# Kernel tuning notes

Measured on AMD Instinct MI355X. Metric: run time of the kernel, lower is better.

## Reference

```python
import jax, jax.numpy as jnp
from jax import lax
import numpy as np

D_MODEL = 1024
BATCH = 8
SEQ = 2048
DEPTH = 2
DEC_BATCH = 128
DEC_SEQ = 1
PAST_LEN = 16384

N_EVEN = (DEPTH + 1) // 2
N_ODD = DEPTH // 2
CONV_CH = D_MODEL // 2
CONV_K = 31
DN_HEAD_DIM = 128
DN_HEADS = (D_MODEL // 2) // DN_HEAD_DIM
DN_WIDTH = DN_HEADS * DN_HEAD_DIM
QKV_CH = 3 * DN_WIDTH
SC_K = 4
DN_CHUNK = 64
EVEN_IN = 3 * CONV_CH + QKV_CH + DN_WIDTH + 2 * DN_HEADS
EVEN_MIX = CONV_CH + DN_WIDTH
EVEN_SPLITS = (CONV_CH, 2 * CONV_CH, 3 * CONV_CH, 3 * CONV_CH + QKV_CH,
               3 * CONV_CH + QKV_CH + DN_WIDTH, 3 * CONV_CH + QKV_CH + DN_WIDTH + DN_HEADS)
POOL_WINDOWS = (2, 4, 8, 16)
POOL_WIDTH = D_MODEL
POOL_GROUP = POOL_WIDTH // len(POOL_WINDOWS)
POOL_BUF = max(POOL_WINDOWS) - 1
N_MEM = 256
XA_HEADS = 4
XA_HEAD_DIM = D_MODEL // XA_HEADS
XA_WIDTH = XA_HEADS * XA_HEAD_DIM
EPS = 1e-6


def rms_norm(x, g):
    xf = x.astype(jnp.float32)
    y = xf * lax.rsqrt(jnp.mean(xf * xf, axis=-1, keepdims=True) + EPS)
    return y.astype(x.dtype) * g.astype(x.dtype)


def layer_norm(x, g, b):
    xf = x.astype(jnp.float32)
    xc = xf - jnp.mean(xf, axis=-1, keepdims=True)
    y = xc * lax.rsqrt(jnp.mean(xc * xc, axis=-1, keepdims=True) + EPS)
    return y.astype(x.dtype) * g.astype(x.dtype) + b.astype(x.dtype)


def l2_normalize(x):
    return x * lax.rsqrt(jnp.sum(x * x, axis=-1, keepdims=True) + EPS)


def causal_depthwise_conv(x, buf, w):
    k_len, ch = w.shape
    xp = jnp.concatenate([buf.astype(x.dtype), x], axis=1)
    y = lax.conv_general_dilated(xp, w.astype(x.dtype)[:, None, :], window_strides=(1,), padding='VALID',
                                 dimension_numbers=('NWC', 'WIO', 'NWC'), feature_group_count=ch)
    return y, xp[:, xp.shape[1] - (k_len - 1):]


def gated_delta_chunked(q, k, v, g, beta, s0):
    b, t, h, dk = q.shape
    dv = v.shape[-1]
    c = DN_CHUNK
    n = t // c

    def blocks(a):
        return jnp.moveaxis(a.reshape((b, n, c, h) + a.shape[3:]), 3, 1)

    q, k, v, g, beta = blocks(q * dk ** -0.5), blocks(k), blocks(v), blocks(g), blocks(beta)
    gc = jnp.cumsum(g, axis=-1)
    incl = jnp.tril(jnp.ones((c, c), dtype=bool))
    strict = jnp.tril(jnp.ones((c, c), dtype=bool), -1)
    diff = gc[..., :, None] - gc[..., None, :]
    decay = jnp.where(incl, jnp.exp(jnp.where(incl, diff, 0.0)), 0.0)
    kb = k * beta[..., None]
    a_low = jnp.where(strict, jnp.einsum('bhnid,bhnjd->bhnij', kb, k) * decay, 0.0)
    rhs = jnp.concatenate([v * beta[..., None], kb * jnp.exp(gc)[..., None]], axis=-1)
    sol = lax.linalg.triangular_solve(a_low + jnp.eye(c, dtype=a_low.dtype), rhs, left_side=True,
                                      lower=True, unit_diagonal=True)
    u, w = sol[..., :dv], sol[..., dv:]
    qk = jnp.where(incl, jnp.einsum('bhnid,bhnjd->bhnij', q, k) * decay, 0.0)
    q_dec = q * jnp.exp(gc)[..., None]
    k_dec = k * jnp.exp(gc[..., -1:] - gc)[..., None]
    g_last = jnp.exp(gc[..., -1])

    def step(s, xs):
        u_n, w_n, qd_n, kd_n, qk_n, gl_n = xs
        v_new = u_n - jnp.einsum('bhcd,bhde->bhce', w_n, s)
        o_n = jnp.einsum('bhcd,bhde->bhce', qd_n, s) + jnp.einsum('bhcj,bhje->bhce', qk_n, v_new)
        s = s * gl_n[..., None, None] + jnp.einsum('bhcd,bhce->bhde', kd_n, v_new)
        return s, o_n

    xs = tuple(jnp.moveaxis(a, 2, 0) for a in (u, w, q_dec, k_dec, qk, g_last))
    s_fin, o = lax.scan(step, s0, xs)
    o = jnp.transpose(o, (1, 0, 3, 2, 4)).reshape(b, t, h, dv)
    return o, s_fin


def gated_delta_recurrent(q, k, v, g, beta, s0):
    q = q * q.shape[-1] ** -0.5

    def step(s, xs):
        q_t, k_t, v_t, g_t, b_t = xs
        s = s * jnp.exp(g_t)[..., None, None]
        v_new = (v_t - jnp.einsum('bhd,bhde->bhe', k_t, s)) * b_t[..., None]
        s = s + jnp.einsum('bhd,bhe->bhde', k_t, v_new)
        return s, jnp.einsum('bhd,bhde->bhe', q_t, s)

    xs = tuple(jnp.moveaxis(a, 1, 0) for a in (q, k, v, g, beta))
    s_fin, o = lax.scan(step, s0, xs)
    return jnp.moveaxis(o, 0, 1), s_fin


def even_mixer(h, conv_buf, qkv_buf, s0, w_in, dw_w, dw_b, ln_g, ln_b, sc_w, a_log, dt_bias, dn_g, w_out,
               recurrent):
    b, t, _ = h.shape
    p = h @ w_in
    glu_val, glu_gate, gate_a, qkv, z, beta_l, a_l = jnp.split(p, EVEN_SPLITS, axis=-1)
    c, conv_buf_new = causal_depthwise_conv(glu_val * jax.nn.sigmoid(glu_gate), conv_buf, dw_w)
    c = jax.nn.silu(layer_norm(c + dw_b.astype(c.dtype), ln_g, ln_b))
    a_out = c * jax.nn.silu(gate_a)
    qkv_c, qkv_buf_new = causal_depthwise_conv(qkv, qkv_buf, sc_w)
    qkv_c = jax.nn.silu(qkv_c).astype(jnp.float32).reshape(b, t, 3, DN_HEADS, DN_HEAD_DIM)
    q = l2_normalize(qkv_c[:, :, 0])
    k = l2_normalize(qkv_c[:, :, 1])
    v = qkv_c[:, :, 2]
    beta = jax.nn.sigmoid(beta_l.astype(jnp.float32))
    g = -jnp.exp(a_log.astype(jnp.float32)) * jax.nn.softplus(a_l.astype(jnp.float32) + dt_bias.astype(jnp.float32))
    delta = gated_delta_recurrent if recurrent else gated_delta_chunked
    o, s_new = delta(q, k, v, g, beta, s0.astype(jnp.float32))
    o = rms_norm(o, dn_g) * jax.nn.silu(z.astype(jnp.float32).reshape(b, t, DN_HEADS, DN_HEAD_DIM))
    b_out = o.reshape(b, t, DN_WIDTH).astype(h.dtype)
    y = jnp.concatenate([a_out, b_out], axis=-1) @ w_out
    return y, conv_buf_new, qkv_buf_new, s_new.astype(s0.dtype)


def causal_multiscale_pool(u, buf, start_pos):
    b, t, ch = u.shape
    up = jnp.concatenate([buf.astype(u.dtype), u], axis=1)
    cs = jnp.cumsum(up.astype(jnp.float32), axis=1)
    cs = jnp.concatenate([jnp.zeros((b, 1, ch), jnp.float32), cs], axis=1)
    pos = start_pos + jnp.arange(t)
    end = cs[:, POOL_BUF + 1:POOL_BUF + 1 + t]
    means = []
    for gi, win in enumerate(POOL_WINDOWS):
        sl = slice(gi * POOL_GROUP, (gi + 1) * POOL_GROUP)
        begin = cs[:, POOL_BUF + 1 - win:POOL_BUF + 1 - win + t, sl]
        cnt = jnp.minimum(pos + 1, win).astype(jnp.float32)
        means.append((end[..., sl] - begin) / cnt[None, :, None])
    pooled = jnp.concatenate(means, axis=-1) - u.astype(jnp.float32)
    return pooled.astype(u.dtype), up[:, up.shape[1] - POOL_BUF:]


def odd_mixer(h, pool_buf, w_in, w_pool, b_pool, scale, w_out, start_pos):
    b, t, _ = h.shape
    u, gate = jnp.split(h @ w_in, 2, axis=-1)
    pooled, buf_new = causal_multiscale_pool(u, pool_buf, start_pos)
    z = jnp.einsum('btgc,gcd->btgd', pooled.reshape(b, t, len(POOL_WINDOWS), POOL_GROUP), w_pool) + b_pool
    z = z.reshape(b, t, POOL_WIDTH) * scale * jax.nn.silu(gate)
    return z @ w_out, buf_new


def memory_cross_attention(h, mk, mv, wq, wo):
    b, t, _ = h.shape
    q = (h @ wq).reshape(b, t, XA_HEADS, XA_HEAD_DIM)
    s = jnp.einsum('bthd,bmhd->bhtm', q, mk.astype(q.dtype)).astype(jnp.float32) * XA_HEAD_DIM ** -0.5
    pr = jax.nn.softmax(s, axis=-1).astype(q.dtype)
    o = jnp.einsum('bhtm,bmhd->bthd', pr, mv.astype(q.dtype)).reshape(b, t, XA_WIDTH)
    return o @ wo


def trunk(x, conv_bufs, qkv_bufs, dn_states, pool_bufs, mem_k, mem_v, prm, start_pos, recurrent):
    new_conv, new_qkv, new_dn, new_pool = [], [], [], []
    for l in range(DEPTH):
        h = rms_norm(x, prm['norm_mix'][l])
        if l % 2 == 0:
            e = l // 2
            y, cb, qb, st = even_mixer(h, conv_bufs[e], qkv_bufs[e], dn_states[e], prm['w_in_even'][e],
                                       prm['dw_w'][e], prm['dw_b'][e], prm['ln_a_g'][e], prm['ln_a_b'][e],
                                       prm['sc_w'][e], prm['a_log'][e], prm['dt_bias'][e],
                                       prm['dn_norm_g'][e], prm['w_out_even'][e], recurrent)
            new_conv.append(cb)
            new_qkv.append(qb)
            new_dn.append(st)
        else:
            o = l // 2
            y, pb = odd_mixer(h, pool_bufs[o], prm['w_in_odd'][o], prm['w_pool'][o], prm['b_pool'][o],
                              prm['pool_scale'][o], prm['w_out_odd'][o], start_pos)
            new_pool.append(pb)
        x = x + y
        h = rms_norm(x, prm['norm_xattn'][l])
        x = x + memory_cross_attention(h, mem_k[l], mem_v[l], prm['w_xq'][l], prm['w_xo'][l])
    y = rms_norm(x, prm['norm_final'])
    return y, jnp.stack(new_conv), jnp.stack(new_qkv), jnp.stack(new_dn), jnp.stack(new_pool)


def setup_inputs(seed: int = 0) -> dict:
    key = jax.random.key(seed)
    ks = jax.random.split(key, 40)

    def nrm(k, shape, scale):
        return jax.random.normal(k, shape, jnp.float32) * scale

    dt = jnp.exp(jax.random.uniform(ks[20], (N_EVEN, DN_HEADS), jnp.float32, np.log(1e-3), np.log(1e-1)))
    return {
        'x_prompt': nrm(ks[0], (BATCH, SEQ, D_MODEL), 1.0),
        'x_sample': nrm(ks[1], (DEC_BATCH, DEC_SEQ, D_MODEL), 1.0),
        'state_conv_a': nrm(ks[2], (N_EVEN, DEC_BATCH, CONV_K - 1, CONV_CH), 0.5),
        'state_qkv_conv': nrm(ks[3], (N_EVEN, DEC_BATCH, SC_K - 1, QKV_CH), 1.0),
        'state_delta': nrm(ks[4], (N_EVEN, DEC_BATCH, DN_HEADS, DN_HEAD_DIM, DN_HEAD_DIM), 0.1),
        'state_pool': nrm(ks[5], (N_ODD, DEC_BATCH, POOL_BUF, POOL_WIDTH), 1.0),
        'cache_mem_k': nrm(ks[6], (DEPTH, DEC_BATCH, N_MEM, XA_HEADS, XA_HEAD_DIM), 1.0),
        'cache_mem_v': nrm(ks[7], (DEPTH, DEC_BATCH, N_MEM, XA_HEADS, XA_HEAD_DIM), 1.0),
        'mem_prompt': nrm(ks[8], (BATCH, N_MEM, D_MODEL), 1.0),
        'norm_mix': 1.0 + nrm(ks[9], (DEPTH, D_MODEL), 0.02),
# ... rest of the reference not shown
```

## Files before the change

kernel.hip:

```cpp
#include <hip/hip_runtime.h>
#include <hip/hip_cooperative_groups.h>
#include <cstdio>
namespace cg = cooperative_groups;

#define DI __device__ __forceinline__
typedef unsigned short bfr;
using bf16x8 = __attribute__((ext_vector_type(8))) short;
using f32x16 = __attribute__((ext_vector_type(16))) float;
typedef __bf16 bf2_t __attribute__((ext_vector_type(2)));
typedef float fl2_t __attribute__((ext_vector_type(2)));
typedef unsigned u32x4 __attribute__((ext_vector_type(4)));
#define MFMA32(a, b, c) __builtin_amdgcn_mfma_f32_32x32x16_bf16((a), (b), (c), 0, 0, 0)

constexpr int NROW = 16512;
constexpr int NPR = 16384;
constexpr int DM = 1024;
constexpr int EIN = 3592, EINP = 3584;
constexpr float EPSF = 1e-6f;

constexpr size_t O_Y = 0;
constexpr size_t O_CONVP = 16777216 + 131072;
constexpr size_t O_QKVP = O_CONVP + 122880;
constexpr size_t O_DELTAP = O_QKVP + 36864;
constexpr size_t O_POOLP = O_DELTAP + 524288;
// ... 583 lines not shown
#pragma unroll
    for (int ps = 0; ps < 8; ++ps) {
      const int i = tg + 8 * ps;
      const int tt = t0 - 30 + i;
      const float msk = (tt >= 0) ? 1.f : 0.f;
      float o8[8];
#pragma unroll
      for (int e = 0; e < 4; ++e) {
        o8[2 * e] = bflo(vv[ps][e]) * sigmoidf_(bflo(gg[ps][e])) * msk;
        o8[2 * e + 1] = bfhi(vv[ps][e]) * sigmoidf_(bfhi(gg[ps][e])) * msk;
      }
      if (i < 62) {
        float4 a0 = {o8[0], o8[1], o8[2], o8[3]}, a1 = {o8[4], o8[5], o8[6], o8[7]};
        *(float4*)(sm + i * 256 + c8 * 8) = a0;
        *(float4*)(sm + i * 256 + c8 * 8 + 4) = a1;
      }
    }
    __syncthreads();
  }
  float w[31];
#pragma unroll
  for (int j = 0; j < 31; ++j) w[j] = p.dw_w[j * 512 + c];
  const float bias = p.dw_b[c];
#pragma unroll 1
  for (int o = 0; o < 32; ++o) {
    float acc = bias;
#pragma unroll
    for (int j = 0; j < 31; ++j) acc += w[j] * sm[(o + j) * 256 + tid];
    p.CONV[((size_t)b * 2048 + t0 + o) * 512 + c] = acc;
  }
  if (tile == 63) {
#pragma unroll 1
    for (int j = 0; j < 30; ++j) p.out[O_CONVP + ((size_t)b * 30 + j) * 512 + c] = sm[(32 + j) * 256 + tid];
  }
  __syncthreads();
}

DI void conv_a_sample_item(const Params& p, int s) {
  const int tid = threadIdx.x;
  const size_t row = NPR + s;
#pragma unroll
  for (int cc = 0; cc < 2; ++cc) {
    int c = tid + cc * 256;
    float val = bf2f(p.PB[row * EINP + c]);
    float gate = bf2f(p.PB[row * EINP + 512 + c]);
    float gl = val * sigmoidf_(gate);
    float acc = p.dw_b[c] + p.dw_w[30 * 512 + c] * gl;
#pragma unroll 6
    for (int j = 0; j < 30; ++j) {
      float st = p.state_conv_a[((size_t)s * 30 + j) * 512 + c];
      acc += p.dw_w[j * 512 + c] * st;
      if (j >= 1) p.out[O_CONVS + ((size_t)s * 30 + j - 1) * 512 + c] = st;
    }
    p.out[O_CONVS + ((size_t)s * 30 + 29) * 512 + c] = gl;
    p.CONV[row * 512 + c] = acc;
  }
}

DI void phase_even_pw_conv(const Params& p, char* smem) {
  for (int it = blockIdx.x; it < 1024 + 128; it += gridDim.x) {
    if (it < 1024) conv_a_prompt_item(p, it, (float*)smem);
    else conv_a_sample_item(p, it - 1024);
  }
}
DI void phase_even_pw_qkv(const Params& p) {
  const int lane = threadIdx.x & 63, wid = threadIdx.x >> 6;
  for (int run = blockIdx.x * 4 + wid; run < NPR / 4; run += gridDim.x * 4) qkv_run4(p, run * 4, lane);
  for (int row = NPR + blockIdx.x * 4 + wid; row < NROW; row += gridDim.x * 4) qkv_token<false, false>(p, row, lane);
}
DI void phase_even_pointwise(const Params& p, char* smem) {
  phase_even_pw_conv(p, smem);
  phase_even_pw_qkv(p);
}

DI void chunk_prep(const Params& p, int item, char* smem) {
  const int tid = threadIdx.x, lane = tid & 63, wid = tid >> 6, r = lane & 31, hl = lane >> 5;
  const int n = item & 31, hh = (item >> 5) & 3, b = item >> 7;
  const size_t row0 = (size_t)b * 2048 + n * 64;
  float* gcs = (float*)smem;
  float* betas = gcs + 64;
  float* egs = betas + 64;
  float* kscale = egs + 64;
  bfr* qs = (bfr*)(smem + 1024);
  bfr* ks_ = qs + 64 * 136;
  float* Am = (float*)(smem + 1024 + 2 * 64 * 136 * 2);
  bfr* wsb = qs;
  if (tid < 64) {
    float beta = p.BG[(row0 + tid) * 8 + hh];
    float g = p.BG[(row0 + tid) * 8 + 4 + hh];
    float v = g;
#pragma unroll
    for (int off = 1; off < 64; off <<= 1) {
      float t = __shfl_up(v, off);
      if (lane >= off) v += t;
    }
    float gl = __shfl(v, 63);
    gcs[tid] = v;
    betas[tid] = beta;
    egs[tid] = __expf(v);
    kscale[tid] = __expf(gl - v);
    if (tid == 63) p.GL[item] = __expf(gl);
  }
#pragma unroll
  for (int i = 0; i < 8; ++i) {
    int idx = tid + i * 256, row = idx >> 5, c4 = idx & 31;
    float4 q = *(const float4*)(p.QKV + (row0 + row) * 1536 + hh * 128 + c4 * 4);
    float4 k = *(const float4*)(p.QKV + (row0 + row) * 1536 + 512 + hh * 128 + c4 * 4);
    uint2 qo, ko;
    qo.x = pack2(q.x, q.y); qo.y = pack2(q.z, q.w);
    ko.x = pack2(k.x, k.y); ko.y = pack2(k.z, k.w);
    *(uint2*)(qs + row * 136 + c4 * 4) = qo;
    *(uint2*)(ks_ + row * 136 + c4 * 4) = ko;
  }
  __syncthreads();
  {
    const int mi = wid >> 1, ni = wid & 1;
    f32x16 akk, aqk;
#pragma unroll
    for (int q = 0; q < 16; ++q) { akk[q] = 0.f; aqk[q] = 0.f; }
#pragma unroll
    for (int ks = 0; ks < 8; ++ks) {
      bf16x8 ka = *(const bf16x8*)(ks_ + (mi * 32 + r) * 136 + ks * 16 + hl * 8);
      bf16x8 qa = *(const bf16x8*)(qs + (mi * 32 + r) * 136 + ks * 16 + hl * 8);
      bf16x8 kb = *(const bf16x8*)(ks_ + (ni * 32 + r) * 136 + ks * 16 + hl * 8);
      akk = MFMA32(ka, kb, akk);
      aqk = MFMA32(qa, kb, aqk);
    }
    bfr* qkf = (bfr*)(p.QKF + (size_t)item * 512);
#pragma unroll
    for (int q = 0; q < 16; ++q) {
      int i = mi * 32 + crow(q, hl), j = ni * 32 + r;
      float dec = (i >= j) ? __expf(gcs[i] - gcs[j]) : 0.f;
      Am[i * 68 + j] = (i > j) ? akk[q] * betas[i] * dec : 0.f;
      float qv = (i >= j) ? aqk[q] * dec : 0.f;
      int ksj = j >> 4, jl = j & 15, h2 = (jl >> 2) & 1, jj = ((jl >> 3) << 2) | (jl & 3);
      qkf[((mi * 4 + ksj) * 64 + h2 * 32 + (i & 31)) * 8 + jj] = f2bf(qv);
    }
  }
  {
    uint4* QD = p.QD + (size_t)item * 1024;
#pragma unroll
    for (int i = 0; i < 4; ++i) {
      int idx = tid + i * 256, f = idx >> 6, ln = idx & 63, mt = f >> 3, ks = f & 7, m = ln & 31, h2 = ln >> 5;
      int ri = mt * 32 + m, d0 = ks * 16 + h2 * 4;
      float sc = egs[ri];
      const float* src = p.QKV + (row0 + ri) * 1536 + hh * 128 + d0;
      float4 a = *(const float4*)src, c = *(const float4*)(src + 8);
      uint4 o;
      o.x = pack2(a.x * sc, a.y * sc); o.y = pack2(a.z * sc, a.w * sc);
      o.z = pack2(c.x * sc, c.y * sc); o.w = pack2(c.z * sc, c.w * sc);
      QD[f * 64 + ln] = o;
    }
    uint4* KD = p.KD + (size_t)item * 1024;
#pragma unroll
    for (int i = 0; i < 4; ++i) {
      int idx = tid + i * 256, f = idx >> 6, ln = idx & 63, mt = f >> 2, ks = f & 3, m = ln & 31, h2 = ln >> 5;
      int d = mt * 32 + m;
      float vals[8];
#pragma unroll
      for (int j = 0; j < 8; ++j) {
        int c = ks * 16 + 8 * (j >> 2) + 4 * h2 + (j & 3);
        vals[j] = p.QKV[(row0 + c) * 1536 + 512 + hh * 128 + d] * kscale[c];
      }
      uint4 o;
      o.x = pack2(vals[0], vals[1]); o.y = pack2(vals[2], vals[3]);
      o.z = pack2(vals[4], vals[5]); o.w = pack2(vals[6], vals[7]);
      KD[f * 64 + ln] = o;
    }
  }
  __syncthreads();
  {
    const int c = tid;
    const float* src = (c < 128) ? (p.QKV + row0 * 1536 + 1024 + hh * 128 + c) : (p.QKV + row0 * 1536 + 512 + hh * 128 + (c - 128));
    float sol[64];
#pragma unroll
    for (int i = 0; i < 64; ++i) {
      float rhs = src[(size_t)i * 1536] * betas[i];
      if (c >= 128) rhs *= egs[i];
      float acc = rhs, acc1 = 0.f;
#pragma unroll
      for (int j = 0; j < i; ++j) {
        if (j & 1) acc1 -= Am[i * 68 + j] * sol[j];
        else acc -= Am[i * 68 + j] * sol[j];
      }
      sol[i] = acc + acc1;
    }
    if (c < 128) {
      float* U = p.U + (size_t)item * 8192;
#pragma unroll
      for (int i = 0; i < 64; ++i) U[i * 128 + c] = sol[i];
    } else {
#pragma unroll
      for (int i = 0; i < 64; ++i) wsb[i * 136 + (c - 128)] = f2bf(-sol[i]);
    }
  }
  __syncthreads();
  {
    uint4* WN = p.WN + (size_t)item * 1024;
#pragma unroll
    for (int i = 0; i < 4; ++i) {
      int idx = tid + i * 256, f = idx >> 6, ln = idx & 63, mt = f >> 3, ks = f & 7, m = ln & 31, h2 = ln >> 5;
      int ri = mt * 32 + m, d0 = ks * 16 + h2 * 4;
      uint2 a = *(const uint2*)(wsb + ri * 136 + d0), c = *(const uint2*)(wsb + ri * 136 + d0 + 8);
      uint4 o = {a.x, a.y, c.x, c.y};
      WN[f * 64 + ln] = o;
    }
  }
  __syncthreads();
}

DI void branch_a_final_row(const Params& p, int row, int lane) {
  const float* cr = p.CONV + (size_t)row * 512;
  float4 v[2];
  float s = 0.f;
#pragma unroll
  for (int j = 0; j < 2; ++j) {
    v[j] = ((const float4*)cr)[j * 64 + lane];
    s += v[j].x + v[j].y + v[j].z + v[j].w;
  }
  float mean = wave_sum(s) * (1.0f / 512.0f);
  float vs = 0.f;
#pragma unroll
  for (int j = 0; j < 2; ++j) {
    v[j].x -= mean; v[j].y -= mean; v[j].z -= mean; v[j].w -= mean;
    vs += v[j].x * v[j].x + v[j].y * v[j].y + v[j].z * v[j].z + v[j].w * v[j].w;
  }
  float inv = rsqrtf(wave_sum(vs) * (1.0f / 512.0f) + EPSF);
#pragma unroll
  for (int j = 0; j < 2; ++j) {
    int c = (j * 64 + lane) * 4;
    float4 g = *(const float4*)(p.ln_a_g + c), bb = *(const float4*)(p.ln_a_b + c);
    uint2 gu = *(const uint2*)(p.PB + (size_t)row * EINP + 1024 + c);
    float y0 = siluf_(v[j].x * inv * g.x + bb.x) * siluf_(bflo(gu.x));
    float y1 = siluf_(v[j].y * inv * g.y + bb.y) * siluf_(bfhi(gu.x));
    float y2 = siluf_(v[j].z * inv * g.z + bb.z) * siluf_(bflo(gu.y));
    float y3 = siluf_(v[j].w * inv * g.w + bb.w) * siluf_(bfhi(gu.y));
    uint2 o;
    o.x = pack2(y0, y1); o.y = pack2(y2, y3);
    *(uint2*)(p.MIX + (size_t)row * 1024 + c) = o;
  }
}

DI void delta_sample_item(const Params& p, int item, char* smem) {
  const int s = item >> 2, hh = item & 3, tid = threadIdx.x;
  const size_t row = NPR + s;
  float* ksm = (float*)smem;
  float* qsm = ksm + 128;
  float* part = qsm + 128;
  if (tid < 128) ksm[tid] = p.QKV[row * 1536 + 512 + hh * 128 + tid];
  else qsm[tid - 128] = p.QKV[row * 1536 + hh * 128 + (tid - 128)];
  const float beta = p.BG[row * 8 + hh], a = __expf(p.BG[row * 8 + 4 + hh]);
  __syncthreads();
  const int e = tid & 127, half = tid >> 7, d0 = half * 64;
  const float* S0 = p.state_delta + (((size_t)s * 4 + hh) * 128 + d0) * 128 + e;
  float* So = p.out + O_DELTAS + (((size_t)s * 4 + hh) * 128 + d0) * 128 + e;
  float Sr[64];
  float ksum = 0.f;
#pragma unroll
  for (int i = 0; i < 64; ++i) {
    Sr[i] = S0[(size_t)i * 128] * a;
    ksum += ksm[d0 + i] * Sr[i];
  }
  part[half * 128 + e] = ksum;
  __syncthreads();
  const float kS = part[e] + part[128 + e];
  const float v = p.QKV[row * 1536 + 1024 + hh * 128 + e];
  const float vnew = (v - kS) * beta;
  float oo = 0.f;
#pragma unroll
  for (int i = 0; i < 64; ++i) {
    Sr[i] += ksm[d0 + i] * vnew;
    So[(size_t)i * 128] = Sr[i];
    oo += qsm[d0 + i] * Sr[i];
  }
  __syncthreads();
  part[half * 128 + e] = oo;
  __syncthreads();
  if (half == 0) p.ODN[row * 512 + hh * 128 + e] = part[e] + part[128 + e];
  __syncthreads();
}

DI void phase_chunk_prep(const Params& p, char* smem) {
  for (int it = blockIdx.x; it < 1024; it += gridDim.x) chunk_prep(p, it, smem);
}

DI void scan_item(const Params& p, int item, char* smem) {
  const int tid = threadIdx.x, lane = tid & 63, es = tid >> 6, r = lane & 31, hl = lane >> 5;
  const int b = item >> 2, hh = item & 3;
  u32x4* bufA = (u32x4*)smem;
  u32x4* bufB = (u32x4*)(smem + 32768);
  const u32x4* gWN = (const u32x4*)p.WN + (size_t)item * 32 * 1024;
  const u32x4* gQD = (const u32x4*)p.QD + (size_t)item * 32 * 1024;
  const u32x4* gKD = (const u32x4*)p.KD + (size_t)item * 32 * 1024;
  const u32x4* gQK = (const u32x4*)p.QKF + (size_t)item * 32 * 512;
  const float* gU = p.U + (size_t)item * 32 * 8192;
  const int uo = hl * 4 * 128 + es * 32 + r;
  const int oo = hl * 4 * 512 + es * 32 + r;
#define GLDS(gp, lp) __builtin_amdgcn_global_load_lds((const unsigned*)(gp), (unsigned*)(lp), 16, 0, 0)
  f32x16 S[4];
#pragma unroll
  for (int d = 0; d < 4; ++d)
#pragma unroll
    for (int q = 0; q < 16; ++q) S[d][q] = 0.f;
  f32x16 vn[2], o[2];
#pragma unroll
  for (int i = 0; i < 4; ++i) {
    GLDS(gWN + tid + i * 256, bufA + tid + i * 256);
    GLDS(gQD + tid + i * 256, bufA + 1024 + tid + i * 256);
  }
#pragma unroll
  for (int ct = 0; ct < 2; ++ct)
#pragma unroll
    for (int q = 0; q < 16; ++q) vn[ct][q] = gU[(ct * 32 + crow(q, 0)) * 128 + uo];
  asm volatile("s_waitcnt vmcnt(0)" ::: "memory");
  __syncthreads();
#pragma unroll 1
  for (int n = 0; n < 32; ++n) {
    const int chunk = item * 32 + n;
    const float gl = p.GL[chunk];
    const int n1 = (n + 1 < 32) ? n + 1 : 31;
    {
      const u32x4* k0 = gQK + n * 512;
      const u32x4* d0 = gKD + n * 1024;
#pragma unroll
      for (int i = 0; i < 2; ++i) GLDS(k0 + tid + i * 256, bufB + tid + i * 256);
#pragma unroll
      for (int i = 0; i < 4; ++i) GLDS(d0 + tid + i * 256, bufB + 512 + tid + i * 256);
    }
    {
      bf16x8 Sb[4][2];
#pragma unroll
      for (int d = 0; d < 4; ++d) { Sb[d][0] = pack8(S[d], 0); Sb[d][1] = pack8(S[d], 1); }
#pragma unroll
      for (int ct = 0; ct < 2; ++ct)
#pragma unroll
        for (int q = 0; q < 16; ++q) o[ct][q] = 0.f;
#pragma unroll
      for (int ct = 0; ct < 2; ++ct)
#pragma unroll
        for (int ks = 0; ks < 8; ++ks) {
          bf16x8 aw = __builtin_bit_cast(bf16x8, bufA[(ct * 8 + ks) * 64 + lane]);
          bf16x8 aq = __builtin_bit_cast(bf16x8, bufA[1024 + (ct * 8 + ks) * 64 + lane]);
          vn[ct] = MFMA32(aw, Sb[ks >> 1][ks & 1], vn[ct]);
          o[ct] = MFMA32(aq, Sb[ks >> 1][ks & 1], o[ct]);
        }
    }
    bf16x8 Vb[2][2];
#pragma unroll
    for (int ct = 0; ct < 2; ++ct) { Vb[ct][0] = pack8(vn[ct], 0); Vb[ct][1] = pack8(vn[ct], 1); }
    asm volatile("s_waitcnt vmcnt(0)" ::: "memory");
    __syncthreads();
    {
      const u32x4* w1 = gWN + n1 * 1024;
      const u32x4* q1 = gQD + n1 * 1024;
#pragma unroll
      for (int i = 0; i < 4; ++i) {
        GLDS(w1 + tid + i * 256, bufA + tid + i * 256);
        GLDS(q1 + tid + i * 256, bufA + 1024 + tid + i * 256);
      }
      const float* u1 = gU + n1 * 8192;
#pragma unroll
      for (int ct = 0; ct < 2; ++ct)
#pragma unroll
        for (int q = 0; q < 16; ++q) vn[ct][q] = u1[(ct * 32 + crow(q, 0)) * 128 + uo];
    }
#pragma unroll
    for (int ct = 0; ct < 2; ++ct)
#pragma unroll
      for (int ks = 0; ks < 4; ++ks) {
        bf16x8 a = __builtin_bit_cast(bf16x8, bufB[(ct * 4 + ks) * 64 + lane]);
        o[ct] = MFMA32(a, Vb[ks >> 1][ks & 1], o[ct]);
      }
#pragma unroll
    for (int d = 0; d < 4; ++d) {
#pragma unroll
      for (int q = 0; q < 16; ++q) S[d][q] *= gl;
#pragma unroll
      for (int ks = 0; ks < 4; ++ks) {
        bf16x8 a = __builtin_bit_cast(bf16x8, bufB[512 + (d * 4 + ks) * 64 + lane]);
        S[d] = MFMA32(a, Vb[ks >> 1][ks & 1], S[d]);
      }
    }
    float* od = p.ODN + ((size_t)b * 2048 + n * 64) * 512 + hh * 128;
#pragma unroll
    for (int ct = 0; ct < 2; ++ct)
#pragma unroll
      for (int q = 0; q < 16; ++q) od[(ct * 32 + crow(q, 0)) * 512 + oo] = o[ct][q];
    asm volatile("s_waitcnt vmcnt(0)" ::: "memory");
    __syncthreads();
  }
#undef GLDS
  float* so = p.out + O_DELTAP + ((size_t)(b * 4 + hh) * 128) * 128;
#pragma unroll
  for (int d = 0; d < 4; ++d)
#pragma unroll
    for (int q = 0; q < 16; ++q) so[(d * 32 + crow(q, 0)) * 128 + uo] = S[d][q];
  __syncthreads();
}

DI void phase_scan(const Params& p, char* smem) {
  const int lane = threadIdx.x & 63, wid = threadIdx.x >> 6;
  if (gridDim.x >= 64) {
    if (blockIdx.x < 32) {
      scan_item(p, blockIdx.x, smem);
    } else {
      const int nb = gridDim.x - 32, bi = blockIdx.x - 32;
      for (int it = bi; it < 512; it += nb) delta_sample_item(p, it, smem);
      for (int row = bi * 4 + wid; row < NROW; row += nb * 4) branch_a_final_row(p, row, lane);
    }
  } else {
    for (int it = blockIdx.x; it < 32; it += gridDim.x) scan_item(p, it, smem);
    for (int it = blockIdx.x; it < 512; it += gridDim.x) delta_sample_item(p, it, smem);
    for (int row = blockIdx.x * 4 + wid; row < NROW; row += gridDim.x * 4) branch_a_final_row(p, row, lane);
  }
}

DI void phase_delta_post(const Params& p) {
  const int lane = threadIdx.x & 63, wid = threadIdx.x >> 6;
  const int stride = gridDim.x * 4;
  const float2 g = *(const float2*)(p.dn_norm_g + lane * 2);
  for (int row = blockIdx.x * 4 + wid; row < NROW; row += 2 * stride) {
    const int r1 = row + stride;
    const bool has1 = r1 < NROW;
    const int rows[2] = {row, has1 ? r1 : row};
    float2 o[2][4];
    unsigned zu[2][4];
#pragma unroll
    for (int k = 0; k < 2; ++k)
#pragma unroll
      for (int hh = 0; hh < 4; ++hh) {
        const int ch = hh * 128 + lane * 2;
        o[k][hh] = *(const float2*)(p.ODN + (size_t)rows[k] * 512 + ch);
        zu[k][hh] = *(const unsigned*)(p.PB + (size_t)rows[k] * EINP + 3072 + ch);
      }
#pragma unroll
    for (int k = 0; k < 2; ++k)
#pragma unroll
      for (int hh = 0; hh < 4; ++hh) {
        const int ch = hh * 128 + lane * 2;
        float ss = wave_sum(o[k][hh].x * o[k][hh].x + o[k][hh].y * o[k][hh].y);
        float inv = rsqrtf(ss * (1.0f / 128.0f) + EPSF);
        float y0 = o[k][hh].x * inv * g.x * siluf_(bflo(zu[k][hh]));
        float y1 = o[k][hh].y * inv * g.y * siluf_(bfhi(zu[k][hh]));
        if (k == 0 || has1) *(unsigned*)(p.MIX + (size_t)rows[k] * 1024 + 512 + ch) = pack2(y0, y1);
      }
  }
}

template <bool FIRST, bool HAS_H>
DI void phase_gemm_resid(const Params& p, const bfr* A, const bfr* Wt, const float* gnext, float* ss, char* smem) {
  float* X = p.X;
  bfr* Hn = p.H;
  {
    const float* xs = p.x_sample - (size_t)NPR * 1024;
    gemm_sample<true>(A, 1024, Wt, 1024, 1024, 1024, smem,
                      [=](int row, int col, float v) -> float {
                        const size_t o = (size_t)row * 1024 + col;
                        const float xn = (FIRST ? xs[o] : X[o]) + v;
                        X[o] = xn;
                        if (HAS_H) Hn[o] = f2bf(xn * gnext[col]);
                        return xn;
                      },
                      [=](int row, float s2) { unsafeAtomicAdd(ss + row, s2); });
  }
  for (int t = blockIdx.x; t < 128 * 4; t += gridDim.x) {
    const int mt = t >> 2, nt = t & 3, m0 = mt * 128, n0 = nt * 256;
    f32x16 acc[2][4];
    gemm_mainloop<1024>(A, Wt, 1024, 1024, m0, n0, smem, acc);
    int tid2 = threadIdx.x;
    asm volatile("" : "+v"(tid2));
    const int lane = tid2 & 63, wid = tid2 >> 6, wr = wid >> 1, wc = wid & 1, r = lane & 31, hl = lane >> 5;
    const float* xsrc = FIRST ? p.x_prompt : X;
    const int rbase = m0 + wr * 64 + 4 * hl, cbase = n0 + wc * 128 + r;
#pragma unroll
    for (int i = 0; i < 2; ++i) {
#pragma unroll
      for (int qh = 0; qh < 2; ++qh) {
        float rs[8];
#pragma unroll
        for (int q = 0; q < 8; ++q) rs[q] = 0.f;
#pragma unroll
        for (int jh = 0; jh < 2; ++jh) {
          float xo[2][8];
#pragma unroll
          for (int jj = 0; jj < 2; ++jj)
#pragma unroll
            for (int q = 0; q < 8; ++q)
              xo[jj][q] = xsrc[(rbase + i * 32 + crow(qh * 8 + q, 0)) * 1024 + cbase + (jh * 2 + jj) * 32];
#pragma unroll
          for (int q = 0; q < 8; ++q) {
            const int o = (rbase + i * 32 + crow(qh * 8 + q, 0)) * 1024 + cbase;
#pragma unroll
            for (int jj = 0; jj < 2; ++jj) {
              const int j = jh * 2 + jj;
              const float xn = xo[jj][q] + acc[i][j][qh * 8 + q];
              X[o + j * 32] = xn;
              if (HAS_H) Hn[o + j * 32] = f2bf(xn * gnext[cbase + j * 32]);
              rs[q] += xn * xn;
            }
          }
        }
#pragma unroll
        for (int q = 0; q < 8; ++q) rs[q] = half32_sum_hi(rs[q]);
        if (r == 31) {
#pragma unroll
          for (int q = 0; q < 8; ++q) unsafeAtomicAdd(ss + rbase + i * 32 + crow(qh * 8 + q, 0), rs[q]);
        }
      }
    }
  }
}
DI void phase_gemm_bf16out(const Params& p, const bfr* A, const bfr* Wt, bfr* C, int N, const float* ss, char* smem) {
  const int ntn = N >> 8;
  gemm_sample<false>(A, 1024, Wt, N, 1024, N, smem,
                     [=](int row, int col, float v) -> float {
                       float inv = rsqrtf(ss[row] * (1.0f / 1024.0f) + EPSF);
                       C[(size_t)row * N + col] = f2bf(v * inv);
                       return 0.f;
                     },
                     [=](int, float) {});
  for (int t = blockIdx.x; t < 128 * ntn; t += gridDim.x) {
    int mt = t / ntn, nt = t % ntn;
    gemm_tile<1024>(A, Wt, N, 1024, mt * 128, nt * 256, smem,
              [=](int row, int col, float v) {
                float inv = rsqrtf(ss[row] * (1.0f / 1024.0f) + EPSF);
                C[(size_t)row * N + col] = f2bf(v * inv);
              });
  }
}

DI void attn_prompt_wave(const Params& p, int l, int b, int hh, int tt, bfr* Obuf) {
  const int lane = threadIdx.x & 63, r = lane & 31, hl = lane >> 5;
  const size_t row0 = (size_t)b * 2048 + tt * 32;
  const bfr* Qp = p.ACT2 + (row0 + r) * 1024 + hh * 256 + hl * 8;
  const bfr* Kp = p.KB + (size_t)l * 2097152 + ((size_t)b * 256 + r) * 1024 + hh * 256 + hl * 8;
  f32x16 st[8];
#pragma unroll
  for (int m = 0; m < 8; ++m)
#pragma unroll
    for (int q = 0; q < 16; ++q) st[m][q] = 0.f;
#pragma unroll 2
  for (int ks = 0; ks < 16; ++ks) {
    bf16x8 qf = *(const bf16x8*)(Qp + ks * 16);
#pragma unroll
    for (int m = 0; m < 8; ++m) {
      bf16x8 kf = *(const bf16x8*)(Kp + (size_t)m * 32 * 1024 + ks * 16);
      st[m] = MFMA32(kf, qf, st[m]);
    }
  }
  float mx = -3.0e38f;
#pragma unroll
  for (int m = 0; m < 8; ++m)
#pragma unroll
    for (int q = 0; q < 16; ++q) mx = fmaxf(mx, st[m][q]);
  mx = fmaxf(mx, __shfl_xor(mx, 32));
  float sum = 0.f;
#pragma unroll
  for (int m = 0; m < 8; ++m)
#pragma unroll
    for (int q = 0; q < 16; ++q) {
      float e = __expf((st[m][q] - mx) * 0.0625f);
      st[m][q] = e;
      sum += e;
    }
  sum += __shfl_xor(sum, 32);
  const float inv = 1.0f / sum;
  bf16x8 pb[8][2];
#pragma unroll
  for (int m = 0; m < 8; ++m) { pb[m][0] = pack8(st[m], 0); pb[m][1] = pack8(st[m], 1); }
  const uint4* VT = (const uint4*)(p.VT + (size_t)l * 2097152) + ((size_t)(b * 4 + hh) * 8) * 16 * 64 + lane;
  bfr* Op = Obuf + (row0 + r) * 1024 + hh * 256;
#pragma unroll 1
  for (int half = 0; half < 2; ++half) {
    f32x16 o[4];
#pragma unroll
    for (int d = 0; d < 4; ++d)
#pragma unroll
      for (int q = 0; q < 16; ++q) o[d][q] = 0.f;
#pragma unroll
    for (int ks = 0; ks < 16; ++ks) {
#pragma unroll
      for (int d = 0; d < 4; ++d) {
        bf16x8 vf = ldfrag(VT + ((size_t)(half * 4 + d) * 16 + ks) * 64);
        o[d] = MFMA32(vf, pb[ks >> 1][ks & 1], o[d]);
      }
    }
#pragma unroll
    for (int d = 0; d < 4; ++d)
#pragma unroll
      for (int g4 = 0; g4 < 4; ++g4) {
        int dim = (half * 4 + d) * 32 + 8 * g4 + 4 * hl;
        uint2 ov;
        ov.x = pack2(o[d][g4 * 4 + 0] * inv, o[d][g4 * 4 + 1] * inv);
        ov.y = pack2(o[d][g4 * 4 + 2] * inv, o[d][g4 * 4 + 3] * inv);
        *(uint2*)(Op + dim) = ov;
      }
  }
}

DI void attn_sample_item(const Params& p, int l, int item, char* smem, bfr* Obuf) {
  const int s = item >> 2, hh = item & 3, tid = threadIdx.x, lane = tid & 63, wid = tid >> 6;
  float* qsm = (float*)smem;
  float* sc = qsm + 256;
  float* red = sc + 256;
  const size_t row = NPR + s;
  qsm[tid] = bf2f(p.ACT2[row * 1024 + hh * 256 + tid]);
  __syncthreads();
  const int grp = lane >> 4, l16 = lane & 15;
  float4 q4[4];
#pragma unroll
  for (int j = 0; j < 4; ++j) q4[j] = ((const float4*)qsm)[j * 16 + l16];
  const float* Kb = p.cache_k + ((((size_t)l * 128 + s) * 256) * 4 + hh) * 256;
  const float* Vb = p.cache_v + ((((size_t)l * 128 + s) * 256) * 4 + hh) * 256;
#pragma unroll 8
  for (int ps = 0; ps < 16; ++ps) {
    int mem = wid * 64 + ps * 4 + grp;
    const float4* kr = (const float4*)(Kb + (size_t)mem * 1024);
    float d = 0.f;
#pragma unroll
    for (int j = 0; j < 4; ++j) {
      float4 k4 = kr[j * 16 + l16];
      d += k4.x * q4[j].x + k4.y * q4[j].y + k4.z * q4[j].z + k4.w * q4[j].w;
    }
    d += __shfl_xor(d, 8);
    d += __shfl_xor(d, 4);
    d += __shfl_xor(d, 2);
    d += __shfl_xor(d, 1);
    if (l16 == 0) sc[mem] = d * 0.0625f;
  }
  __syncthreads();
  float sv = sc[tid];
  float m = wave_max(sv);
  if (lane == 0) red[wid] = m;
  __syncthreads();
  m = fmaxf(fmaxf(red[0], red[1]), fmaxf(red[2], red[3]));
  float e = __expf(sv - m);
  float sm_ = wave_sum(e);
  if (lane == 0) red[4 + wid] = sm_;
  sc[tid] = e;
  __syncthreads();
  const float inv = 1.0f / (red[4] + red[5] + red[6] + red[7]);
  float4 acc = {0.f, 0.f, 0.f, 0.f};
  float* partial = (float*)smem + 1024;
#pragma unroll 16
  for (int i = 0; i < 64; ++i) {
    const int mem = wid * 64 + i;
    float4 v4 = *(const float4*)(Vb + (size_t)mem * 1024 + lane * 4);
    const float pm = sc[mem];
    acc.x += pm * v4.x; acc.y += pm * v4.y; acc.z += pm * v4.z; acc.w += pm * v4.w;
  }
  *(float4*)(partial + wid * 256 + lane * 4) = acc;
  __syncthreads();
  const float ov = partial[tid] + partial[256 + tid] + partial[512 + tid] + partial[768 + tid];
  Obuf[row * 1024 + hh * 256 + tid] = f2bf(ov * inv);
  __syncthreads();
}

DI void phase_attn(const Params& p, int l, char* smem) {
  bfr* Obuf = p.ACT3;
  const int half = gridDim.x >> 1;
  const bool upper = (int)blockIdx.x >= half;
  const int bi = upper ? (int)blockIdx.x - half : (int)blockIdx.x;
  const int nb = upper ? (int)gridDim.x - half : half;
  for (int pass = 0; pass < 2; ++pass) {
    const bool do_sample = (pass == 0) != upper;
    if (do_sample) {
      for (int k = bi; k < 256; k += nb) attn_sample_item(p, l, 2 * k + (upper ? 1 : 0), smem, Obuf);
    } else {
      for (int k = bi; k < 256; k += nb) {
        const int u = 2 * k + (upper ? 1 : 0), tt4 = u & 15, hh = (u >> 4) & 3, b = u >> 6;
        attn_prompt_wave(p, l, b, hh, tt4 * 4 + (threadIdx.x >> 6), Obuf);
      }
    }
  }
}

template <int WIN>
DI void pool_elem(const Params& p, int row, int c) {
  const bfr* P2 = p.PB;
  unsigned uu = *(const unsigned*)(P2 + (size_t)row * 2048 + c);
  const float u0 = bflo(uu), u1 = bfhi(uu);
  float s0 = u0, s1 = u1, cnt;
  if (row < NPR) {
    const int t = row & 2047, b = row >> 11;
    if (t >= WIN - 1) {
      cnt = (float)WIN;
      unsigned w[WIN - 1];
#pragma unroll
      for (int j = 1; j < WIN; ++j) w[j - 1] = *(const unsigned*)(P2 + (size_t)(row - j) * 2048 + c);
#pragma unroll
      for (int j = 1; j < WIN; ++j) { s0 += bflo(w[j - 1]); s1 += bfhi(w[j - 1]); }
    } else {
      cnt = (float)(t + 1);
      for (int j = 1; j <= t; ++j) {
        unsigned w = *(const unsigned*)(P2 + (size_t)(row - j) * 2048 + c);
        s0 += bflo(w); s1 += bfhi(w);
      }
    }
    if (t >= 2033) {
      float2 o = {u0, u1};
      *(float2*)(p.out + O_POOLP + ((size_t)b * 15 + (t - 2033)) * 1024 + c) = o;
    }
  } else {
    const int s = row - NPR;
    cnt = (float)WIN;
    const float* sp = p.state_pool + (size_t)s * 15 * 1024 + c;
    float2 st[15];
#pragma unroll
    for (int j = 0; j < 15; ++j) st[j] = *(const float2*)(sp + (size_t)j * 1024);
#pragma unroll
    for (int j = 1; j < WIN; ++j) { s0 += st[15 - j].x; s1 += st[15 - j].y; }
    float* op = p.out + O_POOLS + (size_t)s * 15 * 1024 + c;
#pragma unroll
    for (int j = 0; j < 14; ++j) *(float2*)(op + (size_t)j * 1024) = st[j + 1];
    float2 o = {u0, u1};
    *(float2*)(op + (size_t)14 * 1024) = o;
  }
  *(unsigned*)(p.MIX + (size_t)row * 1024 + c) = pack2(s0 / cnt - u0, s1 / cnt - u1);
}
DI void phase_pool(const Params& p) {
  for (int idx = blockIdx.x * 256 + threadIdx.x; idx < NROW * 512; idx += gridDim.x * 256) {
    const int row = idx >> 9, c = (idx & 511) * 2;
    const int gi = c >> 8;
    if (gi == 0) pool_elem<2>(p, row, c);
    else if (gi == 1) pool_elem<4>(p, row, c);
    else if (gi == 2) pool_elem<8>(p, row, c);
    else pool_elem<16>(p, row, c);
  }
}

DI void phase_gemm_pool(const Params& p, char* smem) {
  const bfr* P2 = p.PB;
  bfr* Z = p.ACT3;
  for (int g = 0; g < 4; ++g) {
    const float* bp = p.b_pool + g * 256;
    const float* sc = p.pool_scale + g * 256;
    gemm_sample<false>(p.MIX + g * 256, 1024, p.WtPool + (size_t)g * 65536, 256, 256, 256, smem,
                       [=](int row, int col, float v) -> float {
                         float gate = bf2f(P2[(size_t)row * 2048 + 1024 + g * 256 + col]);
                         float z = (v + bp[col]) * sc[col] * siluf_(gate);
                         Z[(size_t)row * 1024 + g * 256 + col] = f2bf(z);
                         return 0.f;
                       },
                       [=](int, float) {});
  }
  for (int t = blockIdx.x; t < 128 * 4; t += gridDim.x) {
    int mt = t >> 2, g = t & 3, nt = 0;
    const float* bp = p.b_pool + g * 256;
    const float* sc = p.pool_scale + g * 256;
    gemm_tile<1024>(p.MIX + g * 256, p.WtPool + (size_t)g * 65536, 256, 256, mt * 128, nt * 256, smem,
              [=](int row, int col, float v) {
                float gate = bf2f(P2[(size_t)row * 2048 + 1024 + g * 256 + col]);
                float z = (v + bp[col]) * sc[col] * siluf_(gate);
                Z[(size_t)row * 1024 + g * 256 + col] = f2bf(z);
              });
  }
}

#ifndef ONLY_PHASE
#define ONLY_PHASE -1
#endif
#define PON(n) (ONLY_PHASE < 0 || ONLY_PHASE == (n))
__global__ void __launch_bounds__(256, 2) mega(Params p) {
  __shared__ __attribute__((aligned(16))) char smem[65536];
  cg::grid_group grid = cg::this_grid();
  if (p.phase_lo < -1000) grid.sync();
  volatile LAS unsigned* xst = (volatile LAS unsigned*)(smem + 65520);
  if (threadIdx.x < 4) xst[threadIdx.x] = 0u;
  __syncthreads();
  (void)xcd_barrier_post(p.bar, xst);
#define XB_NOW() do { XcdBarrier b_; b_.bar = p.bar; b_.x = xb_xcc_id(); b_.st = (volatile LAS unsigned*)(smem + 65520); xcd_barrier(b_); } while (0)
#ifndef DUPMASK
#define DUPMASK 0
#endif
#define RUN(n, call) do { if (PON(n) && p.phase_lo <= (n) && (n) <= p.phase_hi) { call; if ((DUPMASK >> (n)) & 1) { XB_NOW(); call; } } if (p.phase_lo <= (n) && (n) < p.phase_hi) XB_NOW(); } while (0)
  RUN(0, phase_prep(p, smem));
  RUN(1, phase_gemm_in_even(p, smem));
  RUN(2, phase_even_pointwise(p, smem));
  RUN(3, phase_chunk_prep(p, smem));
  RUN(4, phase_scan(p, smem));
  RUN(5, phase_delta_post(p));
  RUN(6, (phase_gemm_resid<true, true>(p, p.MIX, p.WtOutE, p.norm_xattn, p.SS, smem)));
  RUN(8, phase_gemm_bf16out(p, p.H, p.WtXq, p.ACT2, 1024, p.SS, smem));
  RUN(9, phase_attn(p, 0, smem));
  RUN(10, (phase_gemm_resid<false, true>(p, p.ACT3, p.WtXo, p.norm_mix + 1024, p.SS + NROW, smem)));
  RUN(12, phase_gemm_bf16out(p, p.H, p.WtInO, p.PB, 2048, p.SS + NROW, smem));
  RUN(13, phase_pool(p));
  RUN(14, phase_gemm_pool(p, smem));
  RUN(15, (phase_gemm_resid<false, true>(p, p.ACT3, p.WtOutO, p.norm_xattn + 1024, p.SS + 2 * NROW, smem)));
  RUN(17, phase_gemm_bf16out(p, p.H, p.WtXq + 1048576, p.ACT2, 1024, p.SS + 2 * NROW, smem));
  RUN(18, phase_attn(p, 1, smem));
  RUN(19, (phase_gemm_resid<false, false>(p, p.ACT3, p.WtXo + 1048576, p.norm_final, p.SS + 3 * NROW, smem)));
  RUN(20, phase_final_norm(p));
}

extern "C" void kernel_launch(void* const* d_in, const int* in_sizes, int n_in, void* d_out, int out_size, void* d_ws,
                              size_t ws_size, hipStream_t stream) {
  static int grid_blocks = 0;
  if (!grid_blocks) {
    int dev = 0, cus = 0, per_cu = 0;
    (void)hipGetDevice(&dev);
    (void)hipDeviceGetAttribute(&cus, hipDeviceAttributeMultiprocessorCount, dev);
    (void)hipOccupancyMaxActiveBlocksPerMultiprocessor(&per_cu, mega, 256, 0);
    if (per_cu < 1) per_cu = 1;
    if (per_cu > 2) per_cu = 2;
    grid_blocks = cus * per_cu;
  }
  Params p{};
  const float** ins = (const float**)&p.x_prompt;
  for (int i = 0; i < 31; ++i) ins[i] = (const float*)d_in[i];
  p.out = (float*)d_out;
  char* w = (char*)d_ws;
  size_t off = 0;
  auto take = [&](size_t bytes) { char* r = w + off; off += (bytes + 255) & ~(size_t)255; return r; };
  p.X = (float*)take((size_t)NROW * 1024 * 4);
  p.QKV = (float*)take((size_t)NROW * 1536 * 4);
  p.BGR = (float*)take((size_t)NROW * 8 * 4);
  p.BG = (float*)take((size_t)NROW * 8 * 4);
  p.CONV = (float*)take((size_t)NROW * 512 * 4);
  p.ODN = (float*)take((size_t)NROW * 512 * 4);
  p.U = (float*)take((size_t)1024 * 8192 * 4);
  p.GL = (float*)take(4096);
  p.SS = (float*)take((size_t)4 * NROW * 4);
  p.H = (bfr*)take((size_t)NROW * 1024 * 2);
  p.PB = (bfr*)take((size_t)NROW * 3584 * 2);
  p.MIX = (bfr*)take((size_t)NROW * 1024 * 2);
  p.ACT2 = (bfr*)take((size_t)NROW * 1024 * 2);
  p.ACT3 = (bfr*)take((size_t)NROW * 1024 * 2);
  p.KB = (bfr*)take((size_t)2 * 2048 * 1024 * 2);
  p.VT = (bfr*)take((size_t)2 * 2048 * 1024 * 2);
  p.MPB = (bfr*)take((size_t)2048 * 1024 * 2);
  p.WtInE = (bfr*)take((size_t)3712 * 1024 * 2);
  p.WtOutE = (bfr*)take((size_t)1024 * 1024 * 2);
  p.WtInO = (bfr*)take((size_t)2048 * 1024 * 2);
  p.WtPool = (bfr*)take((size_t)4 * 256 * 256 * 2);
  p.WtOutO = (bfr*)take((size_t)1024 * 1024 * 2);
  p.WtXq = (bfr*)take((size_t)2 * 1024 * 1024 * 2);
  p.WtXk = (bfr*)take((size_t)2 * 1024 * 1024 * 2);
  p.WtXv = (bfr*)take((size_t)2 * 1024 * 1024 * 2);
  p.WtXo = (bfr*)take((size_t)2 * 1024 * 1024 * 2);
  p.WN = (uint4*)take((size_t)1024 * 1024 * 16);
  p.QD = (uint4*)take((size_t)1024 * 1024 * 16);
  p.KD = (uint4*)take((size_t)1024 * 1024 * 16);
  p.QKF = (uint4*)take((size_t)1024 * 512 * 16);
  p.bar = (unsigned*)take((size_t)XCD_BAR_WORDS * 4);
  if (off > ws_size) {
    fprintf(stderr, "kernel_launch: workspace too small: need %zu have %zu\n", off, ws_size);
    return;
  }
  p.phase_lo = 0;
  p.phase_hi = 20;
  if (hipMemsetAsync(p.bar, 0, (size_t)XCD_BAR_WORDS * 4, stream) != hipSuccess) { fprintf(stderr, "memset failed\n"); return; }
  void* args[] = {&p};
  hipError_t e = hipLaunchCooperativeKernel((void*)mega, dim3(grid_blocks), dim3(256), args, 0, stream);
  if (e != hipSuccess) fprintf(stderr, "cooperative launch failed: %s (grid %d)\n", hipGetErrorString(e), grid_blocks);
}
```

Baseline: 1.694 ms.

## Share K/V tiles through LDS across waves in prompt cross-attention; defer scan output stores

Prompt memory cross-attention now runs one whole block per (batch, head, 4-tile) item. K and V chunks are staged into shared memory with register double-buffering, so the four waves share each load instead of every wave streaming K/V from global memory. Separately, the delta-rule scan keeps each chunk's output in registers and writes it during the next iteration, overlapping those stores with the following chunk's loads and MFMAs. This adds register pressure and block-level barriers.

```diff
diff --git a/kernel.hip b/kernel.hip
--- a/kernel.hip
+++ b/kernel.hip
@@ -909,7 +909,7 @@
   for (int d = 0; d < 4; ++d)
 #pragma unroll
     for (int q = 0; q < 16; ++q) S[d][q] = 0.f;
-  f32x16 vn[2], o[2];
+  f32x16 vn[2], o[2], op[2];
 #pragma unroll
   for (int i = 0; i < 4; ++i) {
     GLDS(gWN + tid + i * 256, bufA + tid + i * 256);
@@ -926,6 +926,13 @@
     const int chunk = item * 32 + n;
     const float gl = p.GL[chunk];
     const int n1 = (n + 1 < 32) ? n + 1 : 31;
+    if (n > 0) {
+      float* odp = p.ODN + ((size_t)b * 2048 + (n - 1) * 64) * 512 + hh * 128;
+#pragma unroll
+      for (int ct = 0; ct < 2; ++ct)
+#pragma unroll
+        for (int q = 0; q < 16; ++q) odp[(ct * 32 + crow(q, 0)) * 512 + oo] = op[ct][q];
+    }
     {
       const u32x4* k0 = gQK + n * 512;
       const u32x4* d0 = gKD + n * 1024;
@@ -988,13 +995,17 @@
         S[d] = MFMA32(a, Vb[ks >> 1][ks & 1], S[d]);
       }
     }
-    float* od = p.ODN + ((size_t)b * 2048 + n * 64) * 512 + hh * 128;
-#pragma unroll
-    for (int ct = 0; ct < 2; ++ct)
-#pragma unroll
-      for (int q = 0; q < 16; ++q) od[(ct * 32 + crow(q, 0)) * 512 + oo] = o[ct][q];
+#pragma unroll
+    for (int ct = 0; ct < 2; ++ct) op[ct] = o[ct];
     asm volatile("s_waitcnt vmcnt(0)" ::: "memory");
     __syncthreads();
+  }
+  {
+    float* odp = p.ODN + ((size_t)b * 2048 + 31 * 64) * 512 + hh * 128;
+#pragma unroll
+    for (int ct = 0; ct < 2; ++ct)
+#pragma unroll
+      for (int q = 0; q < 16; ++q) odp[(ct * 32 + crow(q, 0)) * 512 + oo] = op[ct][q];
   }
 #undef GLDS
   float* so = p.out + O_DELTAP + ((size_t)(b * 4 + hh) * 128) * 128;
@@ -1205,6 +1216,112 @@
   }
 }
 
+DI void attn_prompt_block(const Params& p, int l, int b, int hh, int tt4, char* smem, bfr* Obuf) {
+  int tid = threadIdx.x;
+  asm volatile("" : "+v"(tid));
+  const int lane = tid & 63, wid = tid >> 6, r = lane & 31, hl = lane >> 5;
+  const int row0 = b * 2048 + (tt4 * 4 + wid) * 32;
+  const int qoff = (row0 + r) * 1024 + hh * 256 + hl * 8;
+  const bfr* Kg = p.KB + (size_t)l * 2097152 + (size_t)(b * 256) * 1024 + hh * 256;
+  const u32x4* VTg = (const u32x4*)(p.VT + (size_t)l * 2097152) + (size_t)((b * 4 + hh) * 8) * 16 * 64;
+  bfr* kbuf = (bfr*)smem;
+  u32x4* vbuf = (u32x4*)smem;
+  u32x4 sr[8];
+#define LOADK(c_) do { _Pragma("unroll") for (int i = 0; i < 4; ++i) { const int ch = tid + i * 256; \
+    sr[i] = *(const u32x4*)(Kg + (ch >> 2) * 1024 + (c_) * 32 + (ch & 3) * 8); } } while (0)
+#define STOREK() do { _Pragma("unroll") for (int i = 0; i < 4; ++i) { const int ch = tid + i * 256; \
+    *(u32x4*)(kbuf + (ch >> 2) * 40 + (ch & 3) * 8) = sr[i]; } } while (0)
+#define LOADV(v_, tid) do { _Pragma("unroll") for (int i = 0; i < 8; ++i) { const int idx = tid + i * 256, f = idx >> 6; \
+    sr[i] = VTg[(((v_) >> 1) * 4 + (f >> 3)) * 1024 + (((v_) & 1) * 8 + (f & 7)) * 64 + (idx & 63)]; } } while (0)
+#define STOREV(tid) do { _Pragma("unroll") for (int i = 0; i < 8; ++i) vbuf[tid + i * 256] = sr[i]; } while (0)
+  f32x16 st[8];
+#pragma unroll
+  for (int m = 0; m < 8; ++m)
+#pragma unroll
+    for (int q = 0; q < 16; ++q) st[m][q] = 0.f;
+  LOADK(0);
+  STOREK();
+  __syncthreads();
+#pragma unroll
+  for (int c = 0; c < 8; ++c) {
+    if (c < 7) LOADK(c + 1); else LOADV(0, tid);
+    bf16x8 qf[2];
+#pragma unroll
+    for (int ksl = 0; ksl < 2; ++ksl) qf[ksl] = *(const bf16x8*)(p.ACT2 + qoff + (c * 2 + ksl) * 16);
+#pragma unroll
+    for (int ksl = 0; ksl < 2; ++ksl)
+#pragma unroll
+      for (int m = 0; m < 8; ++m) {
+        bf16x8 kf = *(const bf16x8*)(kbuf + (m * 32 + r) * 40 + ksl * 16 + hl * 8);
+        st[m] = MFMA32(kf, qf[ksl], st[m]);
+      }
+    __syncthreads();
+    if (c < 7) STOREK(); else STOREV(tid);
+    __syncthreads();
+  }
+  float mx = -3.0e38f;
+#pragma unroll
+  for (int m = 0; m < 8; ++m)
+#pragma unroll
+    for (int q = 0; q < 16; ++q) mx = fmaxf(mx, st[m][q]);
+  mx = fmaxf(mx, __shfl_xor(mx, 32));
+  float sum = 0.f;
+#pragma unroll
+  for (int m = 0; m < 8; ++m)
+#pragma unroll
+    for (int q = 0; q < 16; ++q) {
+      float e = __expf((st[m][q] - mx) * 0.0625f);
+      st[m][q] = e;
+      sum += e;
+    }
+  sum += __shfl_xor(sum, 32);
+  const float inv = 1.0f / sum;
+  bf16x8 pb[8][2];
+#pragma unroll
+  for (int m = 0; m < 8; ++m) { pb[m][0] = pack8(st[m], 0); pb[m][1] = pack8(st[m], 1); }
+  int tidv = threadIdx.x;
+  asm volatile("" : "+v"(tidv));
+  const int lanev = tidv & 63, rv = lanev & 31, hlv = lanev >> 5;
+  const int ooff = (b * 2048 + (tt4 * 4 + (tidv >> 6)) * 32 + rv) * 1024 + hh * 256;
+  f32x16 o[4];
+#pragma unroll
+  for (int v = 0; v < 4; ++v) {
+    if (v < 3) LOADV(v + 1, tidv);
+    if ((v & 1) == 0) {
+#pragma unroll
+      for (int d = 0; d < 4; ++d)
+#pragma unroll
+        for (int q = 0; q < 16; ++q) o[d][q] = 0.f;
+    }
+#pragma unroll
+    for (int kk = 0; kk < 8; ++kk)
+#pragma unroll
+      for (int d = 0; d < 4; ++d) {
+        bf16x8 vf = __builtin_bit_cast(bf16x8, vbuf[(d * 8 + kk) * 64 + lanev]);
+        o[d] = MFMA32(vf, pb[((v & 1) * 8 + kk) >> 1][kk & 1], o[d]);
+        if (d == 3) __builtin_amdgcn_sched_barrier(0);
+      }
+    if (v & 1) {
+#pragma unroll
+      for (int d = 0; d < 4; ++d)
+#pragma unroll
+        for (int g4 = 0; g4 < 4; ++g4) {
+          int dim = ((v >> 1) * 4 + d) * 32 + 8 * g4 + 4 * hlv;
+          uint2 ov;
+          ov.x = pack2(o[d][g4 * 4 + 0] * inv, o[d][g4 * 4 + 1] * inv);
+          ov.y = pack2(o[d][g4 * 4 + 2] * inv, o[d][g4 * 4 + 3] * inv);
+          *(uint2*)(Obuf + ooff + dim) = ov;
+        }
+    }
+    __syncthreads();
+    if (v < 3) { STOREV(tidv); __syncthreads(); }
+  }
+#undef LOADK
+#undef STOREK
+#undef LOADV
+#undef STOREV
+}
+
 DI void attn_sample_item(const Params& p, int l, int item, char* smem, bfr* Obuf) {
   const int s = item >> 2, hh = item & 3, tid = threadIdx.x, lane = tid & 63, wid = tid >> 6;
   float* qsm = (float*)smem;
@@ -1276,7 +1393,7 @@
     } else {
       for (int k = bi; k < 256; k += nb) {
         const int u = 2 * k + (upper ? 1 : 0), tt4 = u & 15, hh = (u >> 4) & 3, b = u >> 6;
-        attn_prompt_wave(p, l, b, hh, tt4 * 4 + (threadIdx.x >> 6), Obuf);
+        attn_prompt_block(p, l, b, hh, tt4, smem, Obuf);
       }
     }
   }
```

New measurement: 1.576 ms. 7.0% less time.
